# Kernel tuning notes

Hardware: AMD Instinct MI355X
Metric: run time of the kernel (lower is better)

Reference implementation:

```python
import math
import jax
import jax.numpy as jnp
from jax import lax

D_MODEL = 1024
BATCH = 32
SEQ = 256
DEPTH = 2
DEC_BATCH = 8
DEC_SEQ = 2048
PAST_LEN = 256

GRID_W = 64
EPS = 1e-6
MLA_HEADS = 8
Q_LORA = 384
KV_LORA = 256
QK_NOPE = 64
QK_ROPE = 32
V_HEAD = 64
MLA_W = MLA_HEADS * V_HEAD
ROPE_THETA = 10000.0
Q_BLOCK = 128
CONV_W = 512
CONV_K = 3
GDN_HEADS = 8
GDN_DK = 64
GDN_DV = 64
GDN_QK_W = GDN_HEADS * GDN_DK
GDN_V_W = GDN_HEADS * GDN_DV
GDN_CHUNK = 64
N_BRANCH = 3
IN_SIZES = (Q_LORA, KV_LORA, QK_ROPE, MLA_W,
            CONV_W, CONV_W, CONV_W, CONV_W,
            GDN_QK_W, GDN_QK_W, GDN_V_W, GDN_V_W,
            GDN_HEADS, GDN_HEADS, GDN_HEADS, GDN_HEADS,
            N_BRANCH * D_MODEL)
D_IN = sum(IN_SIZES)


def rms_norm(x, g):
    xf = x.astype(jnp.float32)
    y = xf * lax.rsqrt(jnp.mean(xf * xf, axis=-1, keepdims=True) + EPS)
    return (y * g.astype(jnp.float32)).astype(x.dtype)


def l2_normalize(x):
    return x * lax.rsqrt(jnp.sum(x * x, axis=-1, keepdims=True) + EPS)


def split_columns(u):
    parts, start = [], 0
    for n in IN_SIZES:
        parts.append(u[..., start:start + n])
        start += n
    return parts


def axial_rope_tables(n_tokens):
    rows = n_tokens // GRID_W
    t = jnp.arange(rows * GRID_W)
    row = (t // GRID_W).astype(jnp.float32)
    col = (t % GRID_W).astype(jnp.float32)
    n_freq = QK_ROPE // 4
    inv_freq = ROPE_THETA ** (-jnp.arange(n_freq, dtype=jnp.float32) / n_freq)
    ang = jnp.concatenate([row[:, None] * inv_freq, col[:, None] * inv_freq], axis=-1)
    return jnp.cos(ang), jnp.sin(ang)


def apply_rope(x, cos, sin):
    xf = x.astype(jnp.float32).reshape(x.shape[:-1] + (QK_ROPE // 2, 2))
    x0, x1 = xf[..., 0], xf[..., 1]
    out = jnp.stack([x0 * cos - x1 * sin, x0 * sin + x1 * cos], axis=-1)
    return out.reshape(x.shape).astype(x.dtype)


def short_conv(x, w):
    s = x.shape[1]
    pad = CONV_K // 2
    xp = jnp.pad(x, ((0, 0), (pad, pad), (0, 0)))
    y = xp[:, 0:s] * w[0]
    for i in range(1, CONV_K):
        y = y + xp[:, i:i + s] * w[i]
    return y


def adaln_projection(x, cond, p):
    mod = jax.nn.silu(cond) @ p['w_ada'] + p['b_ada']
    shift, scale, gate = jnp.split(mod[:, None, :], 3, axis=-1)
    h = rms_norm(x, p['norm_g']) * (1.0 + scale) + shift
    return split_columns(h @ p['w_in']), gate


def mla_queries_and_latent(cq, ckv, p):
    b, s, _ = cq.shape
    q = (rms_norm(cq, p['q_norm_g']) @ p['w_uq']).reshape(b, s, MLA_HEADS, QK_NOPE + QK_ROPE)
    return q[..., :QK_NOPE], q[..., QK_NOPE:], rms_norm(ckv, p['kv_norm_g'])


def mla_expand(ckv_n, w_ukv):
    b, s, _ = ckv_n.shape
    kv = (ckv_n @ w_ukv).reshape(b, s, MLA_HEADS, QK_NOPE + V_HEAD)
    return kv[..., :QK_NOPE], kv[..., QK_NOPE:]


def mla_attention(q_nope, q_rope, k_nope, k_rope, v):
    b, sq, h, _ = q_nope.shape
    nb = sq // Q_BLOCK
    scale = (QK_NOPE + QK_ROPE) ** -0.5

    def to_blocks(a):
        return jnp.moveaxis(a.reshape((b, nb, Q_BLOCK) + a.shape[2:]), 1, 0)

    def block(qs):
        qn, qr = qs
        s = (jnp.einsum('bqhd,bkhd->bhqk', qn, k_nope)
             + jnp.einsum('bqhr,bkr->bhqk', qr, k_rope)).astype(jnp.float32) * scale
        pr = jax.nn.softmax(s, axis=-1).astype(v.dtype)
        return jnp.einsum('bhqk,bkhd->bqhd', pr, v)

    o = lax.map(block, (to_blocks(q_nope), to_blocks(q_rope)))
    return jnp.moveaxis(o, 0, 1).reshape(b, sq, h * V_HEAD)


def conv_branch(b_in, c_in, x_in, gate, w):
    return b_in * short_conv(c_in * x_in, w) * jax.nn.silu(gate)


def gated_delta_chunked(q, k, v, g, beta, h0):
    b, s, h, dk = q.shape
    dv = v.shape[-1]
    c = GDN_CHUNK
    n = s // c

    def chunks(a):
        a = a.reshape((b, n, c, h) + a.shape[3:])
        return jnp.moveaxis(jnp.moveaxis(a, 1, 0), 3, 2)

    qc, kc, vc, bc = chunks(q), chunks(k), chunks(v), chunks(beta)
    gc = jnp.cumsum(chunks(g), axis=-1)
    idx = jnp.arange(c)
    lower = idx[:, None] >= idx[None, :]
    strict = idx[:, None] > idx[None, :]
    decay = jnp.exp(jnp.where(lower, gc[..., :, None] - gc[..., None, :], -jnp.inf))
    kb = kc * bc[..., None]
    a_mat = jnp.where(strict, jnp.einsum('nbhik,nbhjk->nbhij', kb, kc) * decay, 0.0) + jnp.eye(c, dtype=jnp.float32)
    rhs = jnp.concatenate([vc * bc[..., None], kb * jnp.exp(gc)[..., None]], axis=-1)
    sol = lax.linalg.triangular_solve(a_mat, rhs, left_side=True, lower=True, unit_diagonal=True)
    u, w = sol[..., :dv], sol[..., dv:]
    attn = jnp.where(lower, jnp.einsum('nbhik,nbhjk->nbhij', qc, kc) * decay, 0.0)
    q_dec = qc * jnp.exp(gc)[..., None]
    g_last = gc[..., -1]
    k_dec = kc * jnp.exp(g_last[..., None] - gc)[..., None]

    def step(state, xs):
        u_i, w_i, qd_i, kd_i, at_i, gl_i = xs
        v_new = u_i - jnp.einsum('bhck,bhkv->bhcv', w_i, state)
        o_i = jnp.einsum('bhck,bhkv->bhcv', qd_i, state) + jnp.einsum('bhij,bhjv->bhiv', at_i, v_new)
        state = state * jnp.exp(gl_i)[..., None, None] + jnp.einsum('bhck,bhcv->bhkv', kd_i, v_new)
        return state, o_i

    h_fin, o = lax.scan(step, h0, (u, w, q_dec, k_dec, attn, g_last))
    o = jnp.swapaxes(jnp.moveaxis(o, 0, 1), 2, 3).reshape(b, s, h, dv)
    return o, h_fin


def gdn_branch(q_in, k_in, v_in, z, a_f, a_b, b_f, b_b, h0, p):
    b, s, _ = q_in.shape
    f32 = jnp.float32
    qkv = jax.nn.silu(short_conv(jnp.concatenate([q_in, k_in, v_in], axis=-1), p['conv_qkv_w'])).astype(f32)
    q = l2_normalize(qkv[..., :GDN_QK_W].reshape(b, s, GDN_HEADS, GDN_DK)) * (GDN_DK ** -0.5)
    k = l2_normalize(qkv[..., GDN_QK_W:2 * GDN_QK_W].reshape(b, s, GDN_HEADS, GDN_DK))
    v = qkv[..., 2 * GDN_QK_W:].reshape(b, s, GDN_HEADS, GDN_DV)
    a_log = p['a_log'].astype(f32)
    dt_bias = p['dt_bias'].astype(f32)
    g_f = -jnp.exp(a_log[0]) * jax.nn.softplus(a_f.astype(f32) + dt_bias[0])
    g_b = -jnp.exp(a_log[1]) * jax.nn.softplus(a_b.astype(f32) + dt_bias[1])
    beta_f = jax.nn.sigmoid(b_f.astype(f32))
    beta_b = jax.nn.sigmoid(b_b.astype(f32))
    h0 = h0.astype(f32)
    o_f, h_f = gated_delta_chunked(q, k, v, g_f, beta_f, h0[:, 0])
    rev = lambda a: jnp.flip(a, axis=1)
    o_r, h_r = gated_delta_chunked(rev(q), rev(k), rev(v), rev(g_b), rev(beta_b), h0[:, 1])
    o = rms_norm(o_f + rev(o_r), p['gdn_norm_g']).reshape(b, s, GDN_V_W).astype(z.dtype) * jax.nn.silu(z)
    return o, jnp.stack([h_f, h_r], axis=1)


def merge_branches(o_a, o_b, o_c, merge_g, p):
    s_a, s_b, s_c = jnp.split(jax.nn.sigmoid(merge_g), N_BRANCH, axis=-1)
    m = s_a * (o_a @ p['w_pa']) + s_b * (o_b @ p['w_pb']) + s_c * (o_c @ p['w_pc'])
    return m @ p['w_o']


def context_layer(x, cond, p):
    b, s, _ = x.shape
    parts, res_gate = adaln_projection(x, cond, p)
    cq, ckv, kpe, gate_a, b_in, c_in, x_in, gate_b, q_in, k_in, v_in, z, a_f, a_b, b_f, b_b, merge_g = parts
    q_nope, q_rope, ckv_n = mla_queries_and_latent(cq, ckv, p)
    k_nope, v = mla_expand(ckv_n, p['w_ukv'])
    o_a = mla_attention(q_nope, q_rope, k_nope, kpe, v) * jax.nn.silu(gate_a)
    o_b = conv_branch(b_in, c_in, x_in, gate_b, p['conv_b_w'])
    h0 = jnp.zeros((b, 2, GDN_HEADS, GDN_DK, GDN_DV), jnp.float32)
    o_c, h_fin = gdn_branch(q_in, k_in, v_in, z, a_f, a_b, b_f, b_b, h0, p)
    x = x + res_gate * merge_branches(o_a, o_b, o_c, merge_g, p)
    return x, ckv_n, kpe, h_fin.astype(x.dtype)


def latent_layer(x, cond, ckv_ctx, kpe_ctx, h_ctx, cos, sin, p):
    parts, res_gate = adaln_projection(x, cond, p)
    cq, ckv, kpe, gate_a, b_in, c_in, x_in, gate_b, q_in, k_in, v_in, z, a_f, a_b, b_f, b_b, merge_g = parts
    q_nope, q_rope, ckv_n = mla_queries_and_latent(cq, ckv, p)
    q_rope = apply_rope(q_rope, cos[:, None, :], sin[:, None, :])
    kpe = apply_rope(kpe, cos, sin)
    k_nope_l, v_l = mla_expand(ckv_n, p['w_ukv'])
    k_nope_c, v_c = mla_expand(ckv_ctx.astype(x.dtype), p['w_ukv'])
    k_nope = jnp.concatenate([k_nope_c, k_nope_l], axis=1)
    k_rope = jnp.concatenate([kpe_ctx.astype(x.dtype), kpe], axis=1)
    v = jnp.concatenate([v_c, v_l], axis=1)
    o_a = mla_attention(q_nope, q_rope, k_nope, k_rope, v) * jax.nn.silu(gate_a)
    o_b = conv_branch(b_in, c_in, x_in, gate_b, p['conv_b_w'])
    o_c, _ = gdn_branch(q_in, k_in, v_in, z, a_f, a_b, b_f, b_b, h_ctx, p)
    return x + res_gate * merge_branches(o_a, o_b, o_c, merge_g, p)


def setup_inputs(seed: int = 0) -> dict:
    key = jax.random.key(seed)
    ks = jax.random.split(key, 32)
    f32 = jnp.float32
    D = D_MODEL

    def nrm(k, shape, scale):
        return jax.random.normal(k, shape, f32) * scale

    a_vals = jax.random.uniform(ks[17], (DEPTH, 2, GDN_HEADS), f32, 1.0, 16.0)
    dt = jnp.exp(jax.random.uniform(ks[18], (DEPTH, 2, GDN_HEADS), f32, math.log(1e-3), math.log(1e-1)))
    return {
        'x_prompt': nrm(ks[0], (BATCH, SEQ, D), 1.0),
        'x_sample': nrm(ks[1], (DEC_BATCH, DEC_SEQ, D), 1.0),
        'c': nrm(ks[2], (DEC_BATCH, D), 1.0),
        'cache_ckv': nrm(ks[3], (DEC_BATCH, DEPTH, PAST_LEN, KV_LORA), 1.0),
        'cache_kpe': nrm(ks[4], (DEC_BATCH, DEPTH, PAST_LEN, QK_ROPE), 1.0),
        'state_gdn': nrm(ks[5], (DEC_BATCH, DEPTH, 2, GDN_HEADS, GDN_DK, GDN_DV), 0.1),
        'c_ctx': nrm(ks[6], (D,), 1.0),
        'norm_g': 1.0 + nrm(ks[7], (DEPTH, D), 0.02),
        'w_ada': nrm(ks[8], (DEPTH, D, 3 * D), 0.5 * D ** -0.5),
        'b_ada': nrm(ks[9], (DEPTH, 3 * D), 0.02),
        'w_in': nrm(ks[10], (DEPTH, D, D_IN), D ** -0.5),
        'q_norm_g': 1.0 + nrm(ks[11], (DEPTH, Q_LORA), 0.02),
        'kv_norm_g': 1.0 + nrm(ks[12], (DEPTH, KV_LORA), 0.02),
        'w_uq': nrm(ks[13], (DEPTH, Q_LORA, MLA_HEADS * (QK_NOPE + QK_ROPE)), Q_LORA ** -0.5),
        'w_ukv': nrm(ks[14], (DEPTH, KV_LORA, MLA_HEADS * (QK_NOPE + V_HEAD)), KV_LORA ** -0.5),
        'conv_b_w': nrm(ks[15], (DEPTH, CONV_K, CONV_W), CONV_K ** -0.5),
        'conv_qkv_w': nrm(ks[16], (DEPTH, CONV_K, 2 * GDN_QK_W + GDN_V_W), CONV_K ** -0.5),
        'a_log': jnp.log(a_vals),
# ... rest of the reference not shown
```

## Files before the change

### kernel.hip

```cpp
#include <hip/hip_runtime.h>
#include <hip/hip_cooperative_groups.h>
#include <cstdio>
namespace cg = cooperative_groups;

typedef unsigned short u16;
typedef __attribute__((ext_vector_type(8))) short bf16x8;
typedef __attribute__((ext_vector_type(4))) short s16x4;
typedef __attribute__((ext_vector_type(16))) float f32x16;
typedef __attribute__((ext_vector_type(2))) __bf16 bf2_t;
typedef __attribute__((ext_vector_type(4))) unsigned u32x4;

#define DI __device__ __forceinline__
#define MFMA32(a, b, c) __builtin_amdgcn_mfma_f32_32x32x16_bf16((a), (b), (c), 0, 0, 0)

constexpr int D = 1024;
constexpr int DIN = 8384;
constexpr int UC = 5312;
constexpr int TG = 8192;
constexpr int KVROWS = 9216;
constexpr int C_CQ = 0, C_CKV = 384, C_KPE = 640, C_GA = 672, C_B = 1184, C_C = 1696, C_X = 2208, C_GB = 2720,
              C_Q = 3232, C_K = 3744, C_V = 4256, C_Z = 4768, C_AB = 5280, C_MG = 5312;
constexpr int LDS_MAIN = 73728;
constexpr int LDS_TOTAL = LDS_MAIN + 4096;
constexpr size_t OUT_CKV = 25165824, OUT_KPE = 29360128, OUT_ST = 29884416;
// ... 82 lines not shown
  }
}

DI void mod_item(const Params& P, int it, float* lds) {
  const int kq4 = it & 3, cg = (it >> 2) % 48, l = it / 192;
  const int c0 = cg * 64;
  int tid = otid();
  float* sc = lds;
  for (int i = tid; i < 9 * 256; i += 256) {
    int b = i >> 8, k = kq4 * 256 + (i & 255);
    float cv = (b == 0) ? P.c_ctx[k] : P.c[(b - 1) * 1024 + k];
    sc[i] = silu_f(cv);
  }
  __syncthreads();
  int col = tid & 63, kq = tid >> 6;
  float acc[9];
#pragma unroll
  for (int b = 0; b < 9; ++b) acc[b] = 0.f;
  const float* w = P.w_ada + (size_t)l * 1024 * 3072 + (size_t)(kq4 * 256 + kq * 64) * 3072 + c0 + col;
#pragma unroll 8
  for (int k = 0; k < 64; ++k) {
    float wv = w[(size_t)k * 3072];
#pragma unroll
    for (int b = 0; b < 9; ++b) acc[b] += sc[b * 256 + kq * 64 + k] * wv;
  }
  float* red = lds + 9 * 256;
#pragma unroll
  for (int b = 0; b < 9; ++b) red[(kq * 9 + b) * 64 + col] = acc[b];
  __syncthreads();
  for (int i = tid; i < 9 * 64; i += 256) {
    int b = i >> 6, cc = i & 63;
    float s = red[(0 * 9 + b) * 64 + cc] + red[(1 * 9 + b) * 64 + cc] + red[(2 * 9 + b) * 64 + cc] + red[(3 * 9 + b) * 64 + cc];
    if (kq4 == 0) s += P.b_ada[l * 3072 + c0 + cc];
    pMOD(P)[(size_t)kq4 * 55296 + (l * 9 + b) * 3072 + c0 + cc] = s;
  }
  __syncthreads();
}
DI float4 mod4(const float* p) {
  float4 a = *(const float4*)p, b = *(const float4*)(p + 55296), c = *(const float4*)(p + 2 * 55296), d = *(const float4*)(p + 3 * 55296);
  return make_float4(a.x + b.x + c.x + d.x, a.y + b.y + c.y + d.y, a.z + b.z + c.z + d.z, a.w + b.w + c.w + d.w);
}

DI void convT_tile(const float* __restrict__ src, int K, int N, u16* __restrict__ dst, const float* __restrict__ g, int tk, int tn, float* lds) {
  int tid = otid();
  int k0 = tk * 64, n0 = tn * 64;
  for (int i = tid; i < 4096; i += 256) {
    int kk = i >> 6, nn = i & 63;
    float v = src[(size_t)(k0 + kk) * N + n0 + nn];
    if (g) v *= g[k0 + kk];
    lds[kk * 65 + nn] = v;
  }
  __syncthreads();
  for (int i = tid; i < 512; i += 256) {
    int nn = i >> 3, kc = (i & 7) * 8;
    float v[8];
#pragma unroll
    for (int j = 0; j < 8; ++j) v[j] = lds[(kc + j) * 65 + nn];
    *(uint4*)&dst[(size_t)(n0 + nn) * K + k0 + kc] = pack8(v);
  }
  __syncthreads();
}

DI void convert_phase(const Params& P, int l, float* lds) {
  for (int it = blockIdx.x; it < 2936; it += gridDim.x) {
    int i = it;
    if (i < 2096) { convT_tile(P.w_in + (size_t)l * 1024 * DIN, 1024, DIN, pWT1(P), nullptr, i % 16, i / 16, lds); continue; }
    i -= 2096;
    if (i < 72) { convT_tile(P.w_uq + (size_t)l * 384 * 768, 384, 768, pWUQ(P), P.q_norm_g + l * 384, i % 6, i / 6, lds); continue; }
    i -= 72;
    if (i < 64) { convT_tile(P.w_ukv + (size_t)l * 256 * 1024, 256, 1024, pWUKVF(P), P.kv_norm_g + l * 256, i % 4, i / 4, lds); continue; }
    i -= 64;
    if (i < 64) { convT_tile(P.w_ukv + (size_t)l * 256 * 1024, 256, 1024, pWUKV(P), nullptr, i % 4, i / 4, lds); continue; }
    i -= 64;
    if (i < 128) { convT_tile(P.w_pa + (size_t)l * 512 * 1024, 512, 1024, pWPA(P), nullptr, i % 8, i / 8, lds); continue; }
    i -= 128;
    if (i < 128) { convT_tile(P.w_pb + (size_t)l * 512 * 1024, 512, 1024, pWPB(P), nullptr, i % 8, i / 8, lds); continue; }
    i -= 128;
    if (i < 128) { convT_tile(P.w_pc + (size_t)l * 512 * 1024, 512, 1024, pWPC(P), nullptr, i % 8, i / 8, lds); continue; }
    i -= 128;
    convT_tile(P.w_o + (size_t)l * 1024 * 1024, 1024, 1024, pWO(P), nullptr, i % 16, i / 16, lds);
  }
}

DI const float* x_row(const Params& P, int l, int tok) {
  if (l == 0) return (tok < 8192) ? P.x_prompt + (size_t)tok * 1024 : P.x_sample + (size_t)(tok - 8192) * 1024;
  return P.out + (size_t)tok * 1024;
}
DI void norm_phase(const Params& P, const Grp& G, int l, bool first = false) {
  int wave = (blockIdx.x * 256 + otid()) >> 6, lane = otid() & 63, nw = gridDim.x * 4;
  const float* ng = P.norm_g + l * 1024;
  for (int r = wave; r < TG; r += nw) {
    int tok = G.tok0 + r;
    const float* xr = x_row(P, l, tok);
    int cond = G.latent ? 1 + G.seq0 + (r >> 11) : 0;
    const float* mod = pMOD(P) + (l * 9 + cond) * 3072;
    float4 v[4];
    float ss = 0.f;
#pragma unroll
    for (int i = 0; i < 4; ++i) {
      v[i] = *(const float4*)(xr + i * 256 + lane * 4);
      ss += v[i].x * v[i].x + v[i].y * v[i].y + v[i].z * v[i].z + v[i].w * v[i].w;
    }
    ss = wave_sum(ss);
    float rstd = rsqrtf(ss * (1.f / 1024.f) + 1e-6f);
#pragma unroll
    for (int i = 0; i < 4; ++i) {
      int col = i * 256 + lane * 4;
      float4 gg = *(const float4*)(ng + col);
      float4 sh = first ? mod4(mod + col) : *(const float4*)(mod + 4 * 55296 + col);
      float4 scl = first ? mod4(mod + 1024 + col) : *(const float4*)(mod + 4 * 55296 + 1024 + col);
      float h0 = v[i].x * rstd * gg.x * (1.f + scl.x) + sh.x;
      float h1 = v[i].y * rstd * gg.y * (1.f + scl.y) + sh.y;
      float h2 = v[i].z * rstd * gg.z * (1.f + scl.z) + sh.z;
      float h3 = v[i].w * rstd * gg.w * (1.f + scl.w) + sh.w;
      *(uint2*)&pH(P)[(size_t)r * 1024 + col] = make_uint2(pk2(h0, h1), pk2(h2, h3));
    }
  }
  if (G.latent) {
    int gt = blockIdx.x * 256 + otid(), nth = gridDim.x * 256;
    for (int i = gt; i < 1024 * 256; i += nth) {
      int row = i >> 8, cc = i & 255;
      int sl = row >> 8, p = row & 255;
      pCKVC(P)[i] = f2bf(P.cache_ckv[(((size_t)(G.seq0 + sl) * 2 + l) * 256 + p) * 256 + cc]);
    }
    for (int i = gt; i < 1024 * 32; i += nth) {
      int row = i >> 5, cc = i & 31;
      int sl = row >> 8, p = row & 255;
      pKR(P)[((size_t)sl * 2304 + p) * 32 + cc] = f2bf(P.cache_kpe[(((size_t)(G.seq0 + sl) * 2 + l) * 256 + p) * 32 + cc]);
    }
  }
}

DI void g_load(u32x4 (&ra)[4], u32x4 (&rb)[4], const u16* ga, const u16* gb, size_t sa32, size_t sb32, int kt) {
#pragma unroll
  for (int i = 0; i < 4; ++i) {
    ra[i] = *(const u32x4*)(ga + i * sa32 + kt * 64);
    rb[i] = *(const u32x4*)(gb + i * sb32 + kt * 64);
  }
}
DI void l_store(const u32x4 (&ra)[4], const u32x4 (&rb)[4], u16* dA, u16* dB, int lrow, int lcol) {
#pragma unroll
  for (int i = 0; i < 4; ++i) {
    *(u32x4*)&dA[(lrow + 32 * i) * 72 + lcol] = ra[i];
    *(u32x4*)&dB[(lrow + 32 * i) * 72 + lcol] = rb[i];
  }
}
DI void t_compute(const u16* cA, const u16* cB, f32x16 (&acc)[2][2]) {
#pragma unroll
  for (int s = 0; s < 4; ++s) {
    bf16x8 a0 = *(const bf16x8*)(cA + s * 16);
    bf16x8 a1 = *(const bf16x8*)(cA + 32 * 72 + s * 16);
    bf16x8 b0 = *(const bf16x8*)(cB + s * 16);
    bf16x8 b1 = *(const bf16x8*)(cB + 32 * 72 + s * 16);
    acc[0][0] = MFMA32(b0, a0, acc[0][0]);
    acc[0][1] = MFMA32(b1, a0, acc[0][1]);
    acc[1][0] = MFMA32(b0, a1, acc[1][0]);
    acc[1][1] = MFMA32(b1, a1, acc[1][1]);
  }
}
DI void gemm_mainloop(const u16* __restrict__ A, int lda, const u16* __restrict__ B, int ldb, int K, u16* lds, f32x16 (&acc)[2][2]) {
  const int tid = otid(), lane = tid & 63, w = tid >> 6, wr = w >> 1, wc = w & 1, r = lane & 31, h = lane >> 5;
  u16* sA = lds;
  u16* sB = lds + 2 * 128 * 72;
  const int lrow = tid >> 3, lcol = (tid & 7) * 8;
  const u16* ga = A + (size_t)lrow * lda + lcol;
  const u16* gb = B + (size_t)swap23(lrow) * ldb + lcol;
  const size_t sa32 = (size_t)32 * lda, sb32 = (size_t)32 * ldb;
  u32x4 ra0[4], rb0[4], ra1[4], rb1[4];
  const int nk = K >> 6;
  const u16* cA = sA + (wr * 64 + r) * 72 + h * 8;
  const u16* cB = sB + (wc * 64 + r) * 72 + h * 8;
  g_load(ra0, rb0, ga, gb, sa32, sb32, 0);
  g_load(ra1, rb1, ga, gb, sa32, sb32, 1);
  l_store(ra0, rb0, sA, sB, lrow, lcol);
  __syncthreads();
  for (int kt = 0; kt < nk; kt += 2) {
    if (kt + 2 < nk) g_load(ra0, rb0, ga, gb, sa32, sb32, kt + 2);
    t_compute(cA, cB, acc);
    l_store(ra1, rb1, sA + 128 * 72, sB + 128 * 72, lrow, lcol);
    __syncthreads();
    if (kt + 3 < nk) g_load(ra1, rb1, ga, gb, sa32, sb32, kt + 3);
    t_compute(cA + 128 * 72, cB + 128 * 72, acc);
    if (kt + 2 < nk) l_store(ra0, rb0, sA, sB, lrow, lcol);
    __syncthreads();
  }
}

template <int UNR = 2, class F>
DI void gemm_epilogue(f32x16 (&acc)[2][2], float* cs, F f) {
  const int tid = otid(), lane = tid & 63, w = tid >> 6, wr = w >> 1, wc = w & 1, r = lane & 31, h = lane >> 5;
#pragma unroll
  for (int mt = 0; mt < 2; ++mt)
#pragma unroll
    for (int nt = 0; nt < 2; ++nt)
#pragma unroll
      for (int q = 0; q < 2; ++q) {
        float v[8];
#pragma unroll
        for (int j = 0; j < 8; ++j) v[j] = acc[mt][nt][8 * q + j];
        f(wr * 64 + mt * 32 + r, wc * 64 + nt * 32 + 16 * q + 8 * h, v);
      }
}

DI void stagger() { if (blockIdx.x >= (gridDim.x >> 1)) __builtin_amdgcn_s_sleep(24); }
DI void gemm1_tile(const Params& P, const Grp& G, int l, int mtile, int ntile, char* ldsraw) {
  u16* lds = (u16*)ldsraw;
  {
    const int m0 = mtile * 128, n0 = ntile * 128;
    f32x16 acc[2][2];
    acc[0][0] = zero16(); acc[0][1] = zero16(); acc[1][0] = zero16(); acc[1][1] = zero16();
    gemm_mainloop(pH(P) + (size_t)m0 * 1024, 1024, pWT1(P) + (size_t)n0 * 1024, 1024, 1024, lds, acc);
    gemm_epilogue(acc, (float*)ldsraw, [&](int row, int col, float* v) {
      int n = n0 + col;
      if (n >= UC) return;
      int lt = m0 + row;
      *(uint4*)&pU(P)[(size_t)lt * UC + n] = pack8(v);
      if (n >= C_KPE && n < C_KPE + 32) {
        int cc = n - C_KPE;
        int sl = lt / G.seqlen, tpos = lt % G.seqlen;
        if (!G.latent) {
          float* dst = P.out + OUT_KPE + (((size_t)sl * 2 + l) * 256 + tpos) * 32 + cc;
          *(float4*)dst = make_float4(v[0], v[1], v[2], v[3]);
          *(float4*)(dst + 4) = make_float4(v[4], v[5], v[6], v[7]);
          *(uint4*)&pKR(P)[(size_t)lt * 32 + cc] = pack8(v);
        } else {
          rope8(v, cc >> 1, tpos);
          *(uint4*)&pKR(P)[((size_t)sl * 2304 + 256 + tpos) * 32 + cc] = pack8(v);
        }
      } else if (n >= C_AB) {
        float* dst = pGAB(P) + (size_t)lt * 32 + (n - C_AB);
        *(float4*)dst = make_float4(v[0], v[1], v[2], v[3]);
        *(float4*)(dst + 4) = make_float4(v[4], v[5], v[6], v[7]);
      }
    });
  }
}
DI void gemm1_phase(const Params& P, const Grp& G, int l, char* ldsraw) {
  for (int it = blockIdx.x; it < 64 * 40; it += gridDim.x) {
    int xcd = it & 7, j = it >> 3;
    int sj = j / 40, q = j % 40;
    int S = xcd + 8 * sj;
    int mtile = (S & 7) * 8 + (q & 7), nidx = (S >> 3) * 5 + (q >> 3);
    gemm1_tile(P, G, l, mtile, nidx < 6 ? nidx : nidx + 2, ldsraw);
  }
}

DI void rowstat(const u16* __restrict__ A, int lda, int K, float* rs) {
  __syncthreads();
  int tid = otid();
  int row = tid >> 1, half = tid & 1;
  const u16* p = A + (size_t)row * lda + half * (K >> 1);
  float ss = 0.f;
  for (int c = 0; c < (K >> 4); ++c) {
    float v[8];
    unpack8(*(const uint4*)(p + c * 8), v);
#pragma unroll
    for (int j = 0; j < 8; ++j) ss += v[j] * v[j];
  }
  ss += __shfl_xor(ss, 1);
  if (half == 0) rs[row] = rsqrtf(ss / (float)K + 1e-6f);
  __syncthreads();
}

DI void qproj_tile(const Params& P, const Grp& G, int it, char* ldsraw) {
  u16* lds = (u16*)ldsraw;
  float* rs = (float*)(ldsraw + LDS_MAIN);
  int mtile = it / 6, ntile = it % 6;
  int m0 = mtile * 128, n0 = ntile * 128;
  const u16* A = pU(P) + (size_t)m0 * UC + C_CQ;
  rowstat(A, UC, 384, rs);
  f32x16 acc[2][2];
  acc[0][0] = zero16(); acc[0][1] = zero16(); acc[1][0] = zero16(); acc[1][1] = zero16();
  gemm_mainloop(A, UC, pWUQ(P) + (size_t)n0 * 384, 384, 384, lds, acc);
  gemm_epilogue(acc, (float*)ldsraw, [&](int row, int col, float* v) {
    int n = n0 + col, lt = m0 + row;
    float s = rs[row];
#pragma unroll
    for (int j = 0; j < 8; ++j) v[j] *= s;
    int d = n % 96;
    if (G.latent && d >= 64) rope8(v, (d - 64) >> 1, lt & 2047);
    *(uint4*)&pQ(P)[(size_t)lt * 768 + n] = pack8(v);
  });
}

DI void kvexp_tile(const Params& P, const Grp& G, int l, int it, char* ldsraw) {
  u16* lds = (u16*)ldsraw;
  float* rs = (float*)(ldsraw + LDS_MAIN);
  int mtile = it >> 3, ntile = it & 7;
  int n0 = ntile * 128;
  const bool cache = mtile >= 64;
  int m0 = (cache ? (mtile - 64) : mtile) * 128;
  const u16* A;
  int lda;
  const u16* W;
  if (!cache) {
    A = pU(P) + (size_t)m0 * UC + C_CKV; lda = UC; W = pWUKVF(P);
    rowstat(A, UC, 256, rs);
  } else {
    A = pCKVC(P) + (size_t)m0 * 256; lda = 256; W = pWUKV(P);
    __syncthreads();
    if (otid() < 128) rs[otid()] = 1.f;
    __syncthreads();
  }
  f32x16 acc[2][2];
  acc[0][0] = zero16(); acc[0][1] = zero16(); acc[1][0] = zero16(); acc[1][1] = zero16();
  gemm_mainloop(A, lda, W + (size_t)n0 * 256, 256, 256, lds, acc);
  gemm_epilogue(acc, (float*)ldsraw, [&](int row, int col, float* v) {
    int n = n0 + col, lr = m0 + row;
    float s = rs[row];
#pragma unroll
    for (int j = 0; j < 8; ++j) v[j] *= s;
    size_t kvrow;
    if (!G.latent) kvrow = lr;
    else if (!cache) kvrow = (size_t)(lr >> 11) * 2304 + 256 + (lr & 2047);
    else kvrow = (size_t)(lr >> 8) * 2304 + (lr & 255);
    *(uint4*)&pKV(P)[kvrow * 1024 + n] = pack8(v);
  });
  if (!G.latent && ntile == 0) {
    const float* kg = P.kv_norm_g + l * 256;
    for (int c = otid(); c < 128 * 32; c += 256) {
      int row = c >> 5, c8 = (c & 31) * 8;
      int lt = m0 + row;
      float v[8];
      unpack8(*(const uint4*)&pU(P)[(size_t)lt * UC + C_CKV + c8], v);
      float s = rs[row];
      float* dst = P.out + OUT_CKV + (((size_t)(lt >> 8) * 2 + l) * 256 + (lt & 255)) * 256 + c8;
      *(float4*)dst = make_float4(v[0] * s * kg[c8], v[1] * s * kg[c8 + 1], v[2] * s * kg[c8 + 2], v[3] * s * kg[c8 + 3]);
      *(float4*)(dst + 4) = make_float4(v[4] * s * kg[c8 + 4], v[5] * s * kg[c8 + 5], v[6] * s * kg[c8 + 6], v[7] * s * kg[c8 + 7]);
    }
    __syncthreads();
  }
}

DI f32x16 mm64_tile(const u16* A, const u16* Bt, int tm, int tn, int r, int h) {
  f32x16 acc = zero16();
  const u16* pa = A + (32 * tm + r) * 72 + 8 * h;
  const u16* pb = Bt + (32 * tn + r) * 72 + 8 * h;
#pragma unroll
  for (int s = 0; s < 4; ++s) acc = MFMA32(*(const bf16x8*)(pa + 16 * s), *(const bf16x8*)(pb + 16 * s), acc);
  return acc;
}

DI void gdn_prep_item(const Params& P, const Grp& G, int l, int it, char* ldsraw) {
  const int tid0 = otid();
  int t2 = it;
  const int N = G.nchunk;
  const int ctok = t2 % N; t2 /= N;
  const int head = t2 & 7, sl = t2 >> 3;
  u16* lds = (u16*)ldsraw;
  u16* Kn = lds;
  u16* Qn = lds + 4608;
  u16* VTb = lds + 9216;
  u16* KTb = lds + 13824;
  u16* KdT = lds + 18432;
  u16* AT = lds + 23040;
  float* Lf = (float*)(lds + 27648);
  float* sm = (float*)(ldsraw + LDS_MAIN);
  float* s_gc = sm; float* s_beta = sm + 64; float* s_eg = sm + 128; float* s_ekd = sm + 192;

  unsigned yp[3][8];
  {
    const int i = tid0 >> 2, part = tid0 & 3;
    const int tpos = ctok * 64 + i;
    const size_t lt = (size_t)sl * G.seqlen + tpos;
#pragma unroll
    for (int m = 0; m < 3; ++m) {
      const int cb = C_Q + m * 512 + head * 64 + part * 16;
      const float* cw = P.conv_qkv_w + (size_t)l * 3 * 1536 + m * 512 + head * 64 + part * 16;
      float y[16];
#pragma unroll
      for (int hf = 0; hf < 2; ++hf) {
        float xc[8], xm[8], xp[8];
        unpack8(*(const uint4*)&pU(P)[lt * UC + cb + hf * 8], xc);
        if (tpos > 0) unpack8(*(const uint4*)&pU(P)[(lt - 1) * UC + cb + hf * 8], xm);
        else { for (int j = 0; j < 8; ++j) xm[j] = 0.f; }
        if (tpos < G.seqlen - 1) unpack8(*(const uint4*)&pU(P)[(lt + 1) * UC + cb + hf * 8], xp);
        else { for (int j = 0; j < 8; ++j) xp[j] = 0.f; }
        float w0[8], w1[8], w2[8];
        *(float4*)&w0[0] = *(const float4*)(cw + hf * 8); *(float4*)&w0[4] = *(const float4*)(cw + hf * 8 + 4);
        *(float4*)&w1[0] = *(const float4*)(cw + 1536 + hf * 8); *(float4*)&w1[4] = *(const float4*)(cw + 1536 + hf * 8 + 4);
        *(float4*)&w2[0] = *(const float4*)(cw + 3072 + hf * 8); *(float4*)&w2[4] = *(const float4*)(cw + 3072 + hf * 8 + 4);
#pragma unroll
        for (int j = 0; j < 8; ++j) y[hf * 8 + j] = silu_f(xm[j] * w0[j] + xc[j] * w1[j] + xp[j] * w2[j]);
      }
      if (m < 2) {
        float sq = 0.f;
#pragma unroll
        for (int j = 0; j < 16; ++j) sq += y[j] * y[j];
        sq += __shfl_xor(sq, 1); sq += __shfl_xor(sq, 2);
        float iq = rsqrtf(sq + 1e-6f) * ((m == 0) ? 0.125f : 1.f);
#pragma unroll
        for (int j = 0; j < 16; ++j) y[j] *= iq;
      }
#pragma unroll
      for (int j = 0; j < 8; ++j) yp[m][j] = pk2(y[2 * j], y[2 * j + 1]);
    }
  }
  int ndir = 2;
  asm volatile("" : "+s"(ndir));
  for (int dir = 0; dir < ndir; ++dir) {
  const int tid = otid(), lane = tid & 63, w = tid >> 6, r = lane & 31, h = lane >> 5;
  const int i = tid >> 2, part = tid & 3;
  if (tid < 64) {
    const int ti = tid;
    const int tp = dir ? (ctok * 64 + 63 - ti) : (ctok * 64 + ti);
    const size_t ltg = (size_t)sl * G.seqlen + tp;
    float a = pGAB(P)[ltg * 32 + dir * 8 + head];
    float b = pGAB(P)[ltg * 32 + 16 + dir * 8 + head];
    float xs = a + P.dt_bias[l * 16 + dir * 8 + head];
    float sp = (xs > 20.f) ? xs : log1pf(__expf(xs));
    float g = -__expf(P.a_log[l * 16 + dir * 8 + head]) * sp;
#pragma unroll
    for (int off = 1; off < 64; off <<= 1) {
      float t = __shfl_up(g, off);
      if (ti >= off) g += t;
    }
    float gl = __shfl(g, 63);
    s_gc[ti] = g; s_beta[ti] = sigmoid_f(b); s_eg[ti] = __expf(g); s_ekd[ti] = __expf(gl - g);
  }
  __syncthreads();
  {
    const int ri = dir ? (63 - i) : i;
    const float be = s_beta[ri], eg = s_eg[ri], ekd = s_ekd[ri];
    *(uint4*)&Qn[ri * 72 + part * 16] = make_uint4(yp[0][0], yp[0][1], yp[0][2], yp[0][3]);
    *(uint4*)&Qn[ri * 72 + part * 16 + 8] = make_uint4(yp[0][4], yp[0][5], yp[0][6], yp[0][7]);
    *(uint4*)&Kn[ri * 72 + part * 16] = make_uint4(yp[1][0], yp[1][1], yp[1][2], yp[1][3]);
    *(uint4*)&Kn[ri * 72 + part * 16 + 8] = make_uint4(yp[1][4], yp[1][5], yp[1][6], yp[1][7]);
#pragma unroll
    for (int j = 0; j < 8; ++j) {
      const int cc = part * 16 + 2 * j;
      const float k0 = bflo(yp[1][j]), k1 = bfhi(yp[1][j]), v0 = bflo(yp[2][j]), v1 = bfhi(yp[2][j]);
      KTb[cc * 72 + ri] = f2bf(k0 * be * eg);  KTb[(cc + 1) * 72 + ri] = f2bf(k1 * be * eg);
      KdT[cc * 72 + ri] = f2bf(k0 * ekd);      KdT[(cc + 1) * 72 + ri] = f2bf(k1 * ekd);
      VTb[cc * 72 + ri] = f2bf(v0 * be);       VTb[(cc + 1) * 72 + ri] = f2bf(v1 * be);
    }
  }
  __syncthreads();
  const int tm = w >> 1, tn = w & 1;
  {
    f32x16 aK = mm64_tile(Kn, Kn, tm, tn, r, h);
    f32x16 aQ = mm64_tile(Qn, Kn, tm, tn, r, h);
    const int jj = 32 * tn + r;
    const float gcj = s_gc[jj];
#pragma unroll
    for (int ii = 0; ii < 16; ++ii) {
      const int ri = 32 * tm + crow(ii, h);
      float dec = (ri >= jj) ? __expf(s_gc[ri] - gcj) : 0.f;
      Lf[ri * 72 + jj] = (ri > jj) ? s_beta[ri] * aK[ii] * dec : 0.f;
      AT[ri * 72 + jj] = f2bf(aQ[ii] * dec);
    }
  }
  __syncthreads();
  float* Pf = (float*)Kn;
// ... 212 lines not shown
    int key = c >> 3, d8 = (c & 7) * 8;
    const u16* src = &kvp[(row0 + key) * 1024 + head * 128 + d8];
    g.k[i2] = *(const u32x4*)src;
    g.v[i2] = *(const u32x4*)(src + 64);
  }
  g.kr = *(const u32x4*)&krp[(row0 + (tid >> 2)) * 32 + (tid & 3) * 8];
}
DI void attn_lstore(const KvRegs& g, u16* Kl, u16* Vt, int tid) {
#pragma unroll
  for (int i2 = 0; i2 < 2; ++i2) {
    int c = tid + 256 * i2;
    int key = c >> 3, d8 = (c & 7) * 8;
    *(u32x4*)&Kl[key * 104 + d8] = g.k[i2];
    u32x4 vv = g.v[i2];
    u16* vd = &Vt[d8 * 72 + key];
    vd[0] = (u16)(vv[0] & 0xffff); vd[72] = (u16)(vv[0] >> 16); vd[144] = (u16)(vv[1] & 0xffff); vd[216] = (u16)(vv[1] >> 16);
    vd[288] = (u16)(vv[2] & 0xffff); vd[360] = (u16)(vv[2] >> 16); vd[432] = (u16)(vv[3] & 0xffff); vd[504] = (u16)(vv[3] >> 16);
  }
  *(u32x4*)&Kl[(tid >> 2) * 104 + 64 + (tid & 3) * 8] = g.kr;
}
DI void attn_tile(const u16* Kl, const u16* Vt, const bf16x8 (&qf)[6], f32x16 (&O)[2], float& mrun, float& lrun, int r, int h) {
  const float sc = 0.14724455f;
  f32x16 st[2];
#pragma unroll
  for (int mt = 0; mt < 2; ++mt) {
    st[mt] = zero16();
#pragma unroll
    for (int s = 0; s < 6; ++s) st[mt] = MFMA32(*(const bf16x8*)&Kl[(32 * mt + r) * 104 + 16 * s + 8 * h], qf[s], st[mt]);
  }
  float mloc = -1e30f;
#pragma unroll
  for (int mt = 0; mt < 2; ++mt)
#pragma unroll
    for (int ii = 0; ii < 16; ++ii) { st[mt][ii] *= sc; mloc = fmaxf(mloc, st[mt][ii]); }
  mloc = fmaxf(mloc, __shfl_xor(mloc, 32));
  const float mnew = fmaxf(mrun, mloc);
  const float alpha = __builtin_amdgcn_exp2f(mrun - mnew);
  mrun = mnew;
  float ps = 0.f;
#pragma unroll
  for (int mt = 0; mt < 2; ++mt)
#pragma unroll
    for (int ii = 0; ii < 16; ++ii) { float p = __builtin_amdgcn_exp2f(st[mt][ii] - mnew); st[mt][ii] = p; ps += p; }
  lrun = lrun * alpha + ps;
#pragma unroll
  for (int ii = 0; ii < 16; ++ii) { O[0][ii] *= alpha; O[1][ii] *= alpha; }
#pragma unroll
  for (int mt = 0; mt < 2; ++mt)
#pragma unroll
    for (int s2 = 0; s2 < 2; ++s2) {
      bf16x8 pb = pack_frag(st[mt], s2);
#pragma unroll
      for (int dvt = 0; dvt < 2; ++dvt) {
        const u16* vp = &Vt[(32 * dvt + r) * 72 + 32 * mt + 16 * s2 + 4 * h];
        s16x4 lo = *(const s16x4*)vp;
        s16x4 hi = *(const s16x4*)(vp + 8);
        bf16x8 va = __builtin_shufflevector(lo, hi, 0, 1, 2, 3, 4, 5, 6, 7);
        O[dvt] = MFMA32(va, pb, O[dvt]);
      }
    }
}

DI void attn_item(const Params& P, const Grp& G, int it, char* ldsraw) {
  const int tid = otid(), lane = tid & 63, w = tid >> 6, r = lane & 31, h = lane >> 5;
  const int nqb = G.seqlen >> 7;
  const int qb = it % nqb, head = (it / nqb) & 7, sl = it / (nqb * 8);
  u16* Kl0 = (u16*)ldsraw;
  u16* Vt0 = Kl0 + 64 * 104;
  u16* Kl1 = Vt0 + 64 * 72;
  u16* Vt1 = Kl1 + 64 * 104;
  const size_t ltq = (size_t)sl * G.seqlen + qb * 128 + w * 32 + r;
  bf16x8 qf[6];
#pragma unroll
  for (int s = 0; s < 6; ++s) qf[s] = *(const bf16x8*)&pQ(P)[ltq * 768 + head * 96 + s * 16 + h * 8];
  const int nkt = G.kvlen >> 6;
  const size_t kvbase = (size_t)sl * G.kvlen;
  const u16* kvp = pKV(P);
  const u16* krp = pKR(P);
  float mrun = -1e30f, lrun = 0.f;
  f32x16 O[2];
  O[0] = zero16(); O[1] = zero16();
  KvRegs g0, g1;
  attn_gload(g0, kvp, krp, kvbase, tid, head);
  attn_gload(g1, kvp, krp, kvbase + 64, tid, head);
  __syncthreads();
  attn_lstore(g0, Kl0, Vt0, tid);
  __syncthreads();
  for (int kt = 0; kt < nkt; kt += 2) {
    if (kt + 2 < nkt) attn_gload(g0, kvp, krp, kvbase + (size_t)(kt + 2) * 64, tid, head);
    attn_tile(Kl0, Vt0, qf, O, mrun, lrun, r, h);
    attn_lstore(g1, Kl1, Vt1, tid);
    __syncthreads();
    if (kt + 3 < nkt) attn_gload(g1, kvp, krp, kvbase + (size_t)(kt + 3) * 64, tid, head);
    attn_tile(Kl1, Vt1, qf, O, mrun, lrun, r, h);
    if (kt + 2 < nkt) attn_lstore(g0, Kl0, Vt0, tid);
    __syncthreads();
  }
  const float ltot = lrun + __shfl_xor(lrun, 32);
  const float inv = 1.f / ltot;
#pragma unroll
  for (int dvt = 0; dvt < 2; ++dvt)
#pragma unroll
    for (int g4 = 0; g4 < 4; ++g4) {
      u16* gp = &pU(P)[ltq * UC + C_GA + head * 64 + 32 * dvt + 8 * g4 + 4 * h];
      uint2 gw = *(const uint2*)gp;
      float o0 = O[dvt][4 * g4] * inv * silu_f(bflo(gw.x));
      float o1 = O[dvt][4 * g4 + 1] * inv * silu_f(bfhi(gw.x));
      float o2 = O[dvt][4 * g4 + 2] * inv * silu_f(bflo(gw.y));
      float o3 = O[dvt][4 * g4 + 3] * inv * silu_f(bfhi(gw.y));
      *(uint2*)gp = make_uint2(pk2(o0, o1), pk2(o2, o3));
    }
}

DI void convb_item(const Params& P, const Grp& G, int l, int it) {
  const int tid = otid();
  const float* cw = P.conv_b_w + (size_t)l * 3 * 512;
  for (int rep = 0; rep < 16; ++rep) {
    int c = tid + 256 * rep;
    int row = c >> 6, c8 = (c & 63) * 8;
    size_t lt = (size_t)it * 64 + row;
    int tpos = (int)(lt % G.seqlen);
    float cc[8], xx[8], pm[8], p0[8], pp[8], bb[8], gg[8];
    unpack8(*(const uint4*)&pU(P)[lt * UC + C_C + c8], cc);
    unpack8(*(const uint4*)&pU(P)[lt * UC + C_X + c8], xx);
#pragma unroll
    for (int j = 0; j < 8; ++j) p0[j] = cc[j] * xx[j];
    if (tpos > 0) {
      unpack8(*(const uint4*)&pU(P)[(lt - 1) * UC + C_C + c8], cc);
      unpack8(*(const uint4*)&pU(P)[(lt - 1) * UC + C_X + c8], xx);
#pragma unroll
      for (int j = 0; j < 8; ++j) pm[j] = cc[j] * xx[j];
    } else { for (int j = 0; j < 8; ++j) pm[j] = 0.f; }
    if (tpos < G.seqlen - 1) {
      unpack8(*(const uint4*)&pU(P)[(lt + 1) * UC + C_C + c8], cc);
      unpack8(*(const uint4*)&pU(P)[(lt + 1) * UC + C_X + c8], xx);
#pragma unroll
      for (int j = 0; j < 8; ++j) pp[j] = cc[j] * xx[j];
    } else { for (int j = 0; j < 8; ++j) pp[j] = 0.f; }
    unpack8(*(const uint4*)&pU(P)[lt * UC + C_B + c8], bb);
    u16* gp = &pU(P)[lt * UC + C_GB + c8];
    unpack8(*(const uint4*)gp, gg);
    float o[8];
#pragma unroll
    for (int j = 0; j < 8; ++j)
      o[j] = bb[j] * (pm[j] * cw[c8 + j] + p0[j] * cw[512 + c8 + j] + pp[j] * cw[1024 + c8 + j]) * silu_f(gg[j]);
    *(uint4*)gp = pack8(o);
  }
}

DI void merge_tile(const Params& P, int it, char* ldsraw) {
  u16* lds = (u16*)ldsraw;
  const int mtile = (it & 7) * 8 + ((it >> 3) & 7), ntile = it >> 6;
  const int m0 = mtile * 128, n0 = ntile * 128;
  float* Mf = pMF(P);
  u16* Mb = pKV(P);
#pragma unroll 1
  for (int br = 0; br < 3; ++br) {
    f32x16 acc[2][2];
    acc[0][0] = zero16(); acc[0][1] = zero16(); acc[1][0] = zero16(); acc[1][1] = zero16();
    gemm_mainloop(pH(P) + (size_t)m0 * 1024, 1024, pWT1(P) + (size_t)(C_MG + br * 1024 + n0) * 1024, 1024, 1024, lds, acc);
    unsigned sg[2][2][4];
#pragma unroll
    for (int a2 = 0; a2 < 2; ++a2)
#pragma unroll
      for (int b2 = 0; b2 < 2; ++b2)
#pragma unroll
        for (int i = 0; i < 4; ++i) {
          unsigned q0 = (unsigned)(sigmoid_f(acc[a2][b2][4 * i]) * 255.f + 0.5f), q1 = (unsigned)(sigmoid_f(acc[a2][b2][4 * i + 1]) * 255.f + 0.5f);
          unsigned q2 = (unsigned)(sigmoid_f(acc[a2][b2][4 * i + 2]) * 255.f + 0.5f), q3 = (unsigned)(sigmoid_f(acc[a2][b2][4 * i + 3]) * 255.f + 0.5f);
          sg[a2][b2][i] = q0 | (q1 << 8) | (q2 << 16) | (q3 << 24);
        }
    acc[0][0] = zero16(); acc[0][1] = zero16(); acc[1][0] = zero16(); acc[1][1] = zero16();
    const int ocol = (br == 0) ? C_GA : (br == 1 ? C_GB : C_Z);
    const u16* Wp = (br == 0) ? pWPA(P) : (br == 1 ? pWPB(P) : pWPC(P));
    gemm_mainloop(pU(P) + (size_t)m0 * UC + ocol, UC, Wp + (size_t)n0 * 512, 512, 512, lds, acc);
#pragma unroll
    for (int a2 = 0; a2 < 2; ++a2)
#pragma unroll
      for (int b2 = 0; b2 < 2; ++b2)
#pragma unroll
        for (int i = 0; i < 4; ++i) {
          const unsigned wq = sg[a2][b2][i];
          acc[a2][b2][4 * i] *= (float)(wq & 255u) * (1.f / 255.f);
          acc[a2][b2][4 * i + 1] *= (float)((wq >> 8) & 255u) * (1.f / 255.f);
          acc[a2][b2][4 * i + 2] *= (float)((wq >> 16) & 255u) * (1.f / 255.f);
          acc[a2][b2][4 * i + 3] *= (float)(wq >> 24) * (1.f / 255.f);
        }
    gemm_epilogue(acc, (float*)ldsraw, [&](int row, int col, float* v) {
      float* mp = Mf + (size_t)(m0 + row) * 1024 + n0 + col;
      if (br > 0) {
        float4 p0 = *(const float4*)mp, p1 = *(const float4*)(mp + 4);
        v[0] += p0.x; v[1] += p0.y; v[2] += p0.z; v[3] += p0.w; v[4] += p1.x; v[5] += p1.y; v[6] += p1.z; v[7] += p1.w;
      }
      if (br < 2) {
        *(float4*)mp = make_float4(v[0], v[1], v[2], v[3]);
        *(float4*)(mp + 4) = make_float4(v[4], v[5], v[6], v[7]);
      } else {
        *(uint4*)&Mb[(size_t)(m0 + row) * 1024 + n0 + col] = pack8(v);
      }
    });
  }
}

DI void out_tile(const Params& P, const Grp& G, int l, int it, char* ldsraw) {
  u16* lds = (u16*)ldsraw;
  const int mtile = (it & 7) * 8 + ((it >> 3) & 7), ntile = it >> 6;
  const int m0 = mtile * 128, n0 = ntile * 128;
  f32x16 acc[2][2];
  acc[0][0] = zero16(); acc[0][1] = zero16(); acc[1][0] = zero16(); acc[1][1] = zero16();
  gemm_mainloop(pKV(P) + (size_t)m0 * 1024, 1024, pWO(P) + (size_t)n0 * 1024, 1024, 1024, lds, acc);
  gemm_epilogue<4>(acc, (float*)ldsraw, [&](int row, int col, float* v) {
    int lt = m0 + row, n = n0 + col;
    int tok = G.tok0 + lt;
    int cond = G.latent ? 1 + G.seq0 + (lt >> 11) : 0;
    const float* gate = pMOD(P) + (l * 9 + cond) * 3072 + 2048 + n;
    const float* xr = x_row(P, l, tok) + n;
    float4 x0 = *(const float4*)xr, x1 = *(const float4*)(xr + 4);
    float4 g0 = *(const float4*)(gate + 4 * 55296), g1 = *(const float4*)(gate + 4 * 55296 + 4);
    float* dst = P.out + (size_t)tok * 1024 + n;
    *(float4*)dst = make_float4(x0.x + g0.x * v[0], x0.y + g0.y * v[1], x0.z + g0.z * v[2], x0.w + g0.w * v[3]);
    *(float4*)(dst + 4) = make_float4(x1.x + g1.x * v[4], x1.y + g1.y * v[5], x1.z + g1.z * v[6], x1.w + g1.w * v[7]);
  });
}

DI void final_norm_phase(const Params& P) {
  int wave = (blockIdx.x * 256 + otid()) >> 6, lane = otid() & 63, nw = gridDim.x * 4;
  for (int r = wave; r < 24576; r += nw) {
    float* xr = P.out + (size_t)r * 1024;
    float4 v[4];
    float ss = 0.f;
#pragma unroll
    for (int i = 0; i < 4; ++i) {
      v[i] = *(const float4*)(xr + i * 256 + lane * 4);
      ss += v[i].x * v[i].x + v[i].y * v[i].y + v[i].z * v[i].z + v[i].w * v[i].w;
    }
    ss = wave_sum(ss);
    float rstd = rsqrtf(ss * (1.f / 1024.f) + 1e-6f);
#pragma unroll
    for (int i = 0; i < 4; ++i) {
      int col = i * 256 + lane * 4;
      float4 gg = *(const float4*)(P.final_norm_g + col);
      *(float4*)(xr + col) = make_float4(v[i].x * rstd * gg.x, v[i].y * rstd * gg.y, v[i].z * rstd * gg.z, v[i].w * rstd * gg.w);
    }
  }
}

#define XB_TMO      128
#define XB_XCNT(j)  (256  + 64 * (j))
#define XB_XSUB(j)  (1280 + 64 * (j))
#define XB_XGEN(j)  (2304 + 64 * (j))
#define XB_TOP      3328
#define XB_TOPGEN   3392
#define XCD_BAR_WORDS 3456
#define XB_SPIN_CAP (1u << 18)
#define LAS __attribute__((address_space(3)))

__device__ __forceinline__ unsigned xb_ld(unsigned* p)              { return __hip_atomic_load(p, __ATOMIC_RELAXED, __HIP_MEMORY_SCOPE_AGENT); }
__device__ __forceinline__ unsigned xb_add(unsigned* p, unsigned v) { return __hip_atomic_fetch_add(p, v, __ATOMIC_RELAXED, __HIP_MEMORY_SCOPE_AGENT); }
__device__ __forceinline__ unsigned xb_xcc_id() { return (unsigned)__builtin_amdgcn_s_getreg((3 << 11) | 20) & 0xFu; }
#define XB_SPIN(cond, bar) do { unsigned _sp = 0; while (cond) { __builtin_amdgcn_s_sleep(1); \
    if ((++_sp & 255u) == 0u) { if (xb_ld(&(bar)[XB_TMO])) break; if (_sp > XB_SPIN_CAP) { atomicAdd(&(bar)[XB_TMO], 1u); break; } } } } while (0)

struct XcdBarrier {
    unsigned* bar; unsigned x;
    volatile LAS unsigned* st;
};

__device__ __forceinline__ XcdBarrier xcd_barrier_post(unsigned* bar, volatile LAS unsigned* st) {
    XcdBarrier b; b.bar = bar; b.x = xb_xcc_id(); b.st = st;
    if (threadIdx.x == 0) (void)xb_add(&bar[XB_XCNT(b.x)], 1u);
    return b;
}
__device__ __forceinline__ void xcd_barrier_complete(unsigned* bar, unsigned x, unsigned& nloc, unsigned& nx) {
    const unsigned G = gridDim.x * gridDim.y * gridDim.z;
    unsigned sum, cnt, mine, sp = 0u;
    for (;;) {
        sum = 0u; cnt = 0u; mine = 0u;
#pragma unroll
        for (unsigned j = 0; j < 16; ++j) { const unsigned c = xb_ld(&bar[XB_XCNT(j)]); sum += c; cnt += (c > 0u) ? 1u : 0u; mine = (j == x) ? c : mine; }
        if (sum == G) break;
        __builtin_amdgcn_s_sleep(1);
        if ((++sp & 255u) == 0u) { if (xb_ld(&bar[XB_TMO])) break; if (sp > XB_SPIN_CAP) { atomicAdd(&bar[XB_TMO], 1u); break; } }
    }
    nloc = mine > 0u ? mine : 1u; nx = cnt > 0u ? cnt : 1u;
}

__device__ __forceinline__ void xcd_barrier(const XcdBarrier& b) {
    asm volatile("s_waitcnt vmcnt(0)" ::: "memory");
    __syncthreads();
    if (threadIdx.x == 0) {
        unsigned* bar = b.bar;
        __builtin_amdgcn_s_waitcnt(0);
        unsigned nloc = b.st[0], nx = b.st[1];
        if (nloc == 0u) { xcd_barrier_complete(bar, b.x, nloc, nx); b.st[0] = nloc; b.st[1] = nx; }
        const unsigned old = xb_add(&bar[XB_XSUB(b.x)], 1u);
        const unsigned gen = old / nloc;
        if (old + 1u == (gen + 1u) * nloc) {
            __builtin_amdgcn_fence(__ATOMIC_RELEASE, "agent");
            asm volatile("s_waitcnt vmcnt(0)" ::: "memory");
            const unsigned og = xb_add(&bar[XB_TOP], 1u);
            const unsigned tg = og / nx;
            if (og + 1u == (tg + 1u) * nx) xb_add(&bar[XB_TOPGEN], 1u);
            else XB_SPIN(xb_ld(&bar[XB_TOPGEN]) == tg, bar);
            __builtin_amdgcn_fence(__ATOMIC_ACQUIRE, "agent");
            xb_add(&bar[XB_XGEN(b.x)], 1u);
            asm volatile("s_waitcnt vmcnt(0)" ::: "memory");
        } else {
            XB_SPIN(xb_ld(&bar[XB_XGEN(b.x)]) == gen, bar);
            __builtin_amdgcn_fence(__ATOMIC_ACQUIRE, "agent");
            asm volatile("s_waitcnt vmcnt(0)" ::: "memory");
        }
    }
    __syncthreads();
}

#ifndef PROBE
#define PROBE 0
#endif
#define GSYNC() do { xcd_barrier(xb); if (PROBE & 1) xcd_barrier(xb); } while (0)
__global__ void __launch_bounds__(256, 2) mega(Params P) {
  cg::grid_group grid = cg::this_grid();
  __shared__ __attribute__((aligned(16))) char lds[LDS_TOTAL];
  __shared__ __attribute__((aligned(16))) unsigned xb_words[4];
  __shared__ int s_item;
  if (threadIdx.x < 4) xb_words[threadIdx.x] = 0u;
  __syncthreads();
  const XcdBarrier xb = xcd_barrier_post((unsigned*)(P.ws + O_BAR), (volatile LAS unsigned*)xb_words);
  if (P.out == nullptr) grid.sync();
  for (int it = blockIdx.x; it < 384; it += gridDim.x) mod_item(P, it, (float*)lds);
  convert_phase(P, 0, (float*)lds);
  GSYNC();
  norm_phase(P, make_grp(0), 0, true);
  GSYNC();
  for (int l = 0; l < 2; ++l) {
    if (l == 1) { convert_phase(P, 1, (float*)lds); norm_phase(P, make_grp(0), 1); GSYNC(); }
    for (int g = 0; g < 3; ++g) {
      const Grp G = make_grp(g);
      if (l == 0 && g == 0) {
        float* md = pMOD(P);
        for (int i = blockIdx.x * 256 + threadIdx.x; i < 55296; i += gridDim.x * 256)
          md[4 * 55296 + i] = md[i] + md[55296 + i] + md[2 * 55296 + i] + md[3 * 55296 + i];
      }
      for (int rep = 0; rep < ((PROBE & 2) ? 2 : 1); ++rep) gemm1_phase(P, G, l, lds);
      GSYNC();
      for (int rep = 0; rep < ((PROBE & 4) ? 2 : 1); ++rep) {
        const int nq = 64 * 6, nkv = (G.latent ? 72 : 64) * 8, ngd = 128 * 8, nx = 128;
        for (int it = blockIdx.x; it < nq + nkv + ngd + nx; it += gridDim.x) {
          if (it < ngd) gdn_prep_item(P, G, l, it, lds);
          else if (it < ngd + nx) { const int e = it - ngd; gemm1_tile(P, G, l, e >> 1, 6 + (e & 1), lds); }
          else if (it < ngd + nx + nkv) kvexp_tile(P, G, l, it - ngd - nx, lds);
          else qproj_tile(P, G, it - ngd - nx - nkv, lds);
        }
      }
// ... 52 lines not shown
```

Before: 4.011 ms.

## Keep merge partial sums in registers and stage epilogue through LDS

The merge tile now keeps the running sum of the three gated branch projections in registers, packed as bf16 pairs, instead of writing and re-reading an fp32 global scratch buffer between branches. The branch-projection GEMM uses a simpler single-buffer-per-step mainloop. The generic epilogue is rewritten to transpose accumulators through LDS so each thread writes contiguous 8-element rows, and the MFMA operand order and B-row swizzle are changed to match. Some redundant barriers are removed. Rounding the partial sums to bf16 lowers accuracy, and the LDS staging adds barriers and register pressure.

```diff
diff --git a/kernel.hip b/kernel.hip
--- a/kernel.hip
+++ b/kernel.hip
@@ -258,10 +258,10 @@
     bf16x8 a1 = *(const bf16x8*)(cA + 32 * 72 + s * 16);
     bf16x8 b0 = *(const bf16x8*)(cB + s * 16);
     bf16x8 b1 = *(const bf16x8*)(cB + 32 * 72 + s * 16);
-    acc[0][0] = MFMA32(b0, a0, acc[0][0]);
-    acc[0][1] = MFMA32(b1, a0, acc[0][1]);
-    acc[1][0] = MFMA32(b0, a1, acc[1][0]);
-    acc[1][1] = MFMA32(b1, a1, acc[1][1]);
+    acc[0][0] = MFMA32(a0, b0, acc[0][0]);
+    acc[0][1] = MFMA32(a0, b1, acc[0][1]);
+    acc[1][0] = MFMA32(a1, b0, acc[1][0]);
+    acc[1][1] = MFMA32(a1, b1, acc[1][1]);
   }
 }
 DI void gemm_mainloop(const u16* __restrict__ A, int lda, const u16* __restrict__ B, int ldb, int K, u16* lds, f32x16 (&acc)[2][2]) {
@@ -270,7 +270,7 @@
   u16* sB = lds + 2 * 128 * 72;
   const int lrow = tid >> 3, lcol = (tid & 7) * 8;
   const u16* ga = A + (size_t)lrow * lda + lcol;
-  const u16* gb = B + (size_t)swap23(lrow) * ldb + lcol;
+  const u16* gb = B + (size_t)lrow * ldb + lcol;
   const size_t sa32 = (size_t)32 * lda, sb32 = (size_t)32 * ldb;
   u32x4 ra0[4], rb0[4], ra1[4], rb1[4];
   const int nk = K >> 6;
@@ -292,6 +292,30 @@
   }
 }
 
+DI void gemm_mainloop1(const u16* __restrict__ A, int lda, const u16* __restrict__ B, int ldb, int K, u16* lds, f32x16 (&acc)[2][2]) {
+  const int tid = otid(), lane = tid & 63, w = tid >> 6, wr = w >> 1, wc = w & 1, r = lane & 31, h = lane >> 5;
+  u16* sA = lds;
+  u16* sB = lds + 2 * 128 * 72;
+  const int lrow = tid >> 3, lcol = (tid & 7) * 8;
+  const u16* ga = A + (size_t)lrow * lda + lcol;
+  const u16* gb = B + (size_t)lrow * ldb + lcol;
+  const size_t sa32 = (size_t)32 * lda, sb32 = (size_t)32 * ldb;
+  u32x4 ra[4], rb[4];
+  const int nk = K >> 6;
+  const u16* cA = sA + (wr * 64 + r) * 72 + h * 8;
+  const u16* cB = sB + (wc * 64 + r) * 72 + h * 8;
+  g_load(ra, rb, ga, gb, sa32, sb32, 0);
+  l_store(ra, rb, sA, sB, lrow, lcol);
+  __syncthreads();
+  for (int kt = 0; kt < nk; ++kt) {
+    const int cur = kt & 1;
+    if (kt + 1 < nk) g_load(ra, rb, ga, gb, sa32, sb32, kt + 1);
+    t_compute(cA + cur * 128 * 72, cB + cur * 128 * 72, acc);
+    if (kt + 1 < nk) l_store(ra, rb, sA + (cur ^ 1) * 128 * 72, sB + (cur ^ 1) * 128 * 72, lrow, lcol);
+    __syncthreads();
+  }
+}
+
 template <int UNR = 2, class F>
 DI void gemm_epilogue(f32x16 (&acc)[2][2], float* cs, F f) {
   const int tid = otid(), lane = tid & 63, w = tid >> 6, wr = w >> 1, wc = w & 1, r = lane & 31, h = lane >> 5;
@@ -300,12 +324,19 @@
 #pragma unroll
     for (int nt = 0; nt < 2; ++nt)
 #pragma unroll
-      for (int q = 0; q < 2; ++q) {
-        float v[8];
-#pragma unroll
-        for (int j = 0; j < 8; ++j) v[j] = acc[mt][nt][8 * q + j];
-        f(wr * 64 + mt * 32 + r, wc * 64 + nt * 32 + 16 * q + 8 * h, v);
-      }
+      for (int i = 0; i < 16; ++i) cs[(wr * 64 + mt * 32 + crow(i, h)) * 132 + wc * 64 + nt * 32 + r] = acc[mt][nt][i];
+  __syncthreads();
+#pragma unroll UNR
+  for (int it = 0; it < 8; ++it) {
+    int c = tid + 256 * it;
+    int row = c >> 4, col = (c & 15) * 8;
+    float v[8];
+    float4 a = *(const float4*)&cs[row * 132 + col];
+    float4 b = *(const float4*)&cs[row * 132 + col + 4];
+    v[0] = a.x; v[1] = a.y; v[2] = a.z; v[3] = a.w; v[4] = b.x; v[5] = b.y; v[6] = b.z; v[7] = b.w;
+    f(row, col, v);
+  }
+  __syncthreads();
 }
 
 DI void stagger() { if (blockIdx.x >= (gridDim.x >> 1)) __builtin_amdgcn_s_sleep(24); }
@@ -352,7 +383,6 @@
 }
 
 DI void rowstat(const u16* __restrict__ A, int lda, int K, float* rs) {
-  __syncthreads();
   int tid = otid();
   int row = tid >> 1, half = tid & 1;
   const u16* p = A + (size_t)row * lda + half * (K >> 1);
@@ -404,7 +434,6 @@
     rowstat(A, UC, 256, rs);
   } else {
     A = pCKVC(P) + (size_t)m0 * 256; lda = 256; W = pWUKV(P);
-    __syncthreads();
     if (otid() < 128) rs[otid()] = 1.f;
     __syncthreads();
   }
@@ -923,8 +952,8 @@
   u16* lds = (u16*)ldsraw;
   const int mtile = (it & 7) * 8 + ((it >> 3) & 7), ntile = it >> 6;
   const int m0 = mtile * 128, n0 = ntile * 128;
-  float* Mf = pMF(P);
   u16* Mb = pKV(P);
+  unsigned mp[2][2][8];
 #pragma unroll 1
   for (int br = 0; br < 3; ++br) {
     f32x16 acc[2][2];
@@ -944,7 +973,7 @@
     acc[0][0] = zero16(); acc[0][1] = zero16(); acc[1][0] = zero16(); acc[1][1] = zero16();
     const int ocol = (br == 0) ? C_GA : (br == 1 ? C_GB : C_Z);
     const u16* Wp = (br == 0) ? pWPA(P) : (br == 1 ? pWPB(P) : pWPC(P));
-    gemm_mainloop(pU(P) + (size_t)m0 * UC + ocol, UC, Wp + (size_t)n0 * 512, 512, 512, lds, acc);
+    gemm_mainloop1(pU(P) + (size_t)m0 * UC + ocol, UC, Wp + (size_t)n0 * 512, 512, 512, lds, acc);
 #pragma unroll
     for (int a2 = 0; a2 < 2; ++a2)
 #pragma unroll
@@ -957,19 +986,28 @@
           acc[a2][b2][4 * i + 2] *= (float)((wq >> 16) & 255u) * (1.f / 255.f);
           acc[a2][b2][4 * i + 3] *= (float)(wq >> 24) * (1.f / 255.f);
         }
-    gemm_epilogue(acc, (float*)ldsraw, [&](int row, int col, float* v) {
-      float* mp = Mf + (size_t)(m0 + row) * 1024 + n0 + col;
-      if (br > 0) {
-        float4 p0 = *(const float4*)mp, p1 = *(const float4*)(mp + 4);
-        v[0] += p0.x; v[1] += p0.y; v[2] += p0.z; v[3] += p0.w; v[4] += p1.x; v[5] += p1.y; v[6] += p1.z; v[7] += p1.w;
-      }
-      if (br < 2) {
-        *(float4*)mp = make_float4(v[0], v[1], v[2], v[3]);
-        *(float4*)(mp + 4) = make_float4(v[4], v[5], v[6], v[7]);
-      } else {
+    if (br < 2) {
+#pragma unroll
+      for (int a2 = 0; a2 < 2; ++a2)
+#pragma unroll
+        for (int b2 = 0; b2 < 2; ++b2)
+#pragma unroll
+          for (int i = 0; i < 8; ++i) {
+            float lo = acc[a2][b2][2 * i], hi = acc[a2][b2][2 * i + 1];
+            if (br > 0) { lo += bflo(mp[a2][b2][i]); hi += bfhi(mp[a2][b2][i]); }
+            mp[a2][b2][i] = pk2(lo, hi);
+          }
+    } else {
+#pragma unroll
+      for (int a2 = 0; a2 < 2; ++a2)
+#pragma unroll
+        for (int b2 = 0; b2 < 2; ++b2)
+#pragma unroll
+          for (int i = 0; i < 8; ++i) { acc[a2][b2][2 * i] += bflo(mp[a2][b2][i]); acc[a2][b2][2 * i + 1] += bfhi(mp[a2][b2][i]); }
+      gemm_epilogue(acc, (float*)ldsraw, [&](int row, int col, float* v) {
         *(uint4*)&Mb[(size_t)(m0 + row) * 1024 + n0 + col] = pack8(v);
-      }
-    });
+      });
+    }
   }
 }
 
```

Result: faster. 3.836 ms (-4.4%).
